# Performance work log

Hardware: AMD Instinct MI355X
Metric: run time of the kernel (lower is better)

Reference implementation:

```python
import math
import jax
import jax.numpy as jnp
from jax import lax
import numpy as np


D_MODEL = 2048
BATCH = 2
SEQ = 16384
DEPTH = 2

GRID_W = 64
CTX_LEN = 256
D_MIX = D_MODEL
S5_WIDTH = D_MIX // 4
POOL_WIDTH = D_MIX // 4
RWKV_WIDTH = D_MIX // 2
S5_GROUP = 16
S5_GROUPS = S5_WIDTH // S5_GROUP
S5_STATE = 64
POOL_WINDOWS = (2, 4, 8, 16)
POOL_GROUP = POOL_WIDTH // len(POOL_WINDOWS)
RWKV_HEAD = 64
RWKV_HEADS = RWKV_WIDTH // RWKV_HEAD
RWKV_LORA = 64
RWKV_CONV = 3
N_DIR = 2
IN_SIZES = (S5_WIDTH, S5_WIDTH, POOL_WIDTH, POOL_WIDTH, 3 * RWKV_WIDTH, RWKV_WIDTH, N_DIR * RWKV_LORA, N_DIR * RWKV_LORA)
IN_OFFSETS = tuple(int(s) for s in np.cumsum(IN_SIZES)[:-1])
D_IN = sum(IN_SIZES)
DEEPNORM_ALPHA = (2 * DEPTH) ** 0.25
DEEPNORM_BETA = (8 * DEPTH) ** -0.25
RWKV_DECAY_SCALE = 0.606531
S5_MAX_RE = -1e-4
ADALN_EPS = 1e-6
LN_EPS = 1e-5
GN_EPS = 64e-5
L2_EPS = 1e-12
F32 = jnp.float32


def _layernorm(x, eps):
    x = x.astype(F32)
    mu = jnp.mean(x, axis=-1, keepdims=True)
    var = jnp.mean(jnp.square(x - mu), axis=-1, keepdims=True)
    return (x - mu) * lax.rsqrt(var + eps)


def _modulation(cond, w_ada, b_ada):
    m = jax.nn.silu(cond.astype(F32)) @ w_ada + b_ada
    return jnp.split(m, 3, axis=-1)


def _split_in(z):
    return jnp.split(z, IN_OFFSETS, axis=-1)


def _short_conv(z, w):
    n = z.shape[1]
    pad = w.shape[0] // 2
    zp = jnp.pad(z.astype(F32), ((0, 0), (pad, pad), (0, 0)))
    out = zp[:, 0:n] * w[0]
    for i in range(1, w.shape[0]):
        out = out + zp[:, i:i + n] * w[i]
    return out


def _s5_discretize(lam_re, lam_im, log_step):
    lam = lax.complex(jnp.minimum(lam_re.astype(F32), S5_MAX_RE), lam_im.astype(F32))
    step = jnp.exp(log_step.astype(F32))[..., None]
    log_lam_bar = lam * step
    b_scale = (jnp.exp(log_lam_bar) - 1.0) / lam
    return log_lam_bar, b_scale


def _s5_scan(bu, log_lam_bar, x0, reverse):
    n = bu.shape[0]
    first = n - 1 if reverse else 0
    bu = bu.at[first].add(jnp.exp(log_lam_bar) * x0)
    counts = jnp.ones((n, 1, 1, 1), F32)

    def combine(earlier, later):
        n_e, b_e = earlier
        n_l, b_l = later
        return n_e + n_l, jnp.exp(log_lam_bar * n_l) * b_e + b_l

    _, states = lax.associative_scan(combine, (counts, bu), reverse=reverse)
    return states


def _s5_states(u, init_states, log_lam_bar, b_scale, b_re, b_im):
    bsz, n, _ = u.shape
    ug = u.astype(F32).reshape(bsz, n, S5_GROUPS, S5_GROUP)
    bu = lax.complex(jnp.einsum('bngi,gpi->nbgp', ug, b_re.astype(F32)),
                     jnp.einsum('bngi,gpi->nbgp', ug, b_im.astype(F32)))
    return [_s5_scan(b_scale[d] * bu, log_lam_bar[d], init_states[d], reverse=(d == 1)) for d in range(N_DIR)]


def _s5_readout(u, states, c_re, c_im, d_skip, w_glu, b_glu):
    u = u.astype(F32)
    bsz, n, _ = u.shape
    y = d_skip * u
    for d in range(N_DIR):
        y_d = (jnp.einsum('nbgp,gip->bngi', states[d].real, c_re[d])
               - jnp.einsum('nbgp,gip->bngi', states[d].imag, c_im[d]))
        y = y + y_d.reshape(bsz, n, S5_WIDTH)
    y = jax.nn.gelu(y)
    return y * jax.nn.sigmoid(y @ w_glu + b_glu)


def _box_mean(z, w, axis):
    n = z.shape[axis]
    lo_off = w // 2
    idx = jnp.arange(n)
    lo = jnp.clip(idx - lo_off, 0, n - 1)
    hi = jnp.clip(idx - lo_off + w - 1, 0, n - 1)
    cs = jnp.cumsum(z, axis=axis)
    cs = jnp.concatenate([jnp.zeros_like(lax.slice_in_dim(cs, 0, 1, axis=axis)), cs], axis=axis)
    total = jnp.take(cs, hi + 1, axis=axis) - jnp.take(cs, lo, axis=axis)
    shape = [1] * z.ndim
    shape[axis] = n
    cnt = (hi - lo + 1).astype(z.dtype).reshape(shape)
    return total / cnt


def _pool_branch(u, w_pool, pool_scale, on_grid):
    u = u.astype(F32)
    bsz, n, _ = u.shape
    outs = []
    for g, (ug, win) in enumerate(zip(jnp.split(u, len(POOL_WINDOWS), axis=-1), POOL_WINDOWS)):
        if on_grid:
            rows = n // GRID_W
            grid = ug.reshape(bsz, rows, GRID_W, POOL_GROUP)
            m = _box_mean(_box_mean(grid, win, 1), win, 2).reshape(bsz, n, POOL_GROUP)
        else:
            m = _box_mean(ug, win, 1)
        outs.append((m - ug) @ w_pool[g])
    return jnp.concatenate(outs, axis=-1) * pool_scale


def _rwkv_scan(s0, r, w, k, v, kk, kka, reverse, want_out):
    def step(s, inp):
        w_t, k_t, v_t, kk_t, kka_t = inp[:5]
        s_kk = jnp.einsum('bhvk,bhk->bhv', s, kk_t)
        s = (s * w_t[:, :, None, :] - s_kk[..., None] * kka_t[:, :, None, :]
             + v_t[..., None] * k_t[:, :, None, :])
        if want_out:
            return s, jnp.einsum('bhvk,bhk->bhv', s, inp[5])
        return s, None

    xs = (w, k, v, kk, kka) + ((r,) if want_out else ())
    s_fin, o = lax.scan(step, s0, tuple(jnp.moveaxis(t, 1, 0) for t in xs), reverse=reverse)
    return s_fin, (jnp.moveaxis(o, 0, 1) if want_out else None)


def _rwkv_sequence(rkv, w_codes, a_codes, init_states, w0, w2, a0, a2, k_k, k_a, r_k, gn_w, gn_b, want_out):
    bsz, n = rkv.shape[:2]

    def heads(t):
        return t.astype(F32).reshape(bsz, n, RWKV_HEADS, RWKV_HEAD)

    r, k, v = (heads(t) for t in jnp.split(rkv, 3, axis=-1))
    kk = k * k_k.reshape(RWKV_HEADS, RWKV_HEAD)
    kk = kk / jnp.maximum(jnp.sqrt(jnp.sum(jnp.square(kk), axis=-1, keepdims=True)), L2_EPS)
    k_a_h = k_a.reshape(RWKV_HEADS, RWKV_HEAD)
    w_codes = w_codes.astype(F32).reshape(bsz, n, N_DIR, RWKV_LORA)
    a_codes = a_codes.astype(F32).reshape(bsz, n, N_DIR, RWKV_LORA)
    finals = []
    o_sum = 0.0
    k_sum = 0.0
    for d in range(N_DIR):
        w = heads(jnp.exp(-RWKV_DECAY_SCALE * jax.nn.sigmoid(w0[d] + jnp.tanh(w_codes[:, :, d]) @ w2[d])))
        a = heads(jax.nn.sigmoid(a0[d] + a_codes[:, :, d] @ a2[d]))
        k_d = k * (1.0 + (a - 1.0) * k_a_h)
        s_fin, o = _rwkv_scan(init_states[d], r, w, k_d, v, kk, kk * a, reverse=(d == 1), want_out=want_out)
        finals.append(s_fin)
        if want_out:
            o_sum = o_sum + o
            k_sum = k_sum + k_d
    if not want_out:
        return None, finals
    mu = jnp.mean(o_sum, axis=-1, keepdims=True)
    var = jnp.mean(jnp.square(o_sum - mu), axis=-1, keepdims=True)
    on = ((o_sum - mu) * lax.rsqrt(var + GN_EPS)).reshape(bsz, n, RWKV_WIDTH) * gn_w + gn_b
    bonus = jnp.sum(r * k_sum * r_k, axis=-1, keepdims=True) * v
    return on + bonus.reshape(bsz, n, RWKV_WIDTH), finals


def _merge(ys, gates, w_out):
    return jnp.concatenate([y * jax.nn.silu(g.astype(F32)) for y, g in zip(ys, gates)], axis=-1) @ w_out


def _layer(x, xc, c, c_ctx, w_ada, b_ada, w_in, conv_rkv, s5_lam_re, s5_lam_im, s5_log_step,
           s5_b_re, s5_b_im, s5_c_re, s5_c_im, s5_d, w_glu, b_glu, w_pool, pool_scale,
           rwkv_w0, rwkv_w2, rwkv_a0, rwkv_a2, rwkv_k_k, rwkv_k_a, rwkv_r_k, gn_w, gn_b,
           w_out, ln_g, ln_b, ctx_out):
    bsz = x.shape[0]
    shift, scale, gate = _modulation(c, w_ada, b_ada)
    shift_c, scale_c, gate_c = _modulation(c_ctx, w_ada, b_ada)
    h = _layernorm(x, ADALN_EPS) * (1.0 + scale[:, None]) + shift[:, None]
    hc = _layernorm(xc, ADALN_EPS) * (1.0 + scale_c) + shift_c
    s5_u, s5_g, pool_u, pool_g, rkv, rwkv_g, w_codes, a_codes = _split_in(h @ w_in)
    s5_uc, s5_gc, pool_uc, pool_gc, rkv_c, rwkv_gc, w_codes_c, a_codes_c = _split_in(hc @ w_in)

    log_lam_bar, b_scale = _s5_discretize(s5_lam_re, s5_lam_im, s5_log_step)
    zero_s5 = jnp.zeros((bsz, S5_GROUPS, S5_STATE), jnp.complex64)
    st_c = _s5_states(s5_uc, (zero_s5, zero_s5), log_lam_bar, b_scale, s5_b_re, s5_b_im)
    st = _s5_states(s5_u, (st_c[0][-1], st_c[1][0]), log_lam_bar, b_scale, s5_b_re, s5_b_im)
    y_s5 = _s5_readout(s5_u, st, s5_c_re, s5_c_im, s5_d, w_glu, b_glu)

    y_pool = _pool_branch(pool_u, w_pool, pool_scale, on_grid=True)

    rwkv_p = (rwkv_w0, rwkv_w2, rwkv_a0, rwkv_a2, rwkv_k_k, rwkv_k_a, rwkv_r_k, gn_w, gn_b)
    zero_rw = jnp.zeros((bsz, RWKV_HEADS, RWKV_HEAD, RWKV_HEAD), F32)
    y_rwkv_c, fin_c = _rwkv_sequence(_short_conv(rkv_c, conv_rkv), w_codes_c, a_codes_c,
                                     (zero_rw, zero_rw), *rwkv_p, want_out=ctx_out)
    y_rwkv, _ = _rwkv_sequence(_short_conv(rkv, conv_rkv), w_codes, a_codes, fin_c, *rwkv_p, want_out=True)

    out = _merge((y_s5, y_pool, y_rwkv), (s5_g, pool_g, rwkv_g), w_out)
    x_new = _layernorm(DEEPNORM_ALPHA * x + gate[:, None] * out, LN_EPS) * ln_g + ln_b

    xc_new = None
    if ctx_out:
        y_s5_c = _s5_readout(s5_uc, st_c, s5_c_re, s5_c_im, s5_d, w_glu, b_glu)
        y_pool_c = _pool_branch(pool_uc, w_pool, pool_scale, on_grid=False)
        out_c = _merge((y_s5_c, y_pool_c, y_rwkv_c), (s5_gc, pool_gc, rwkv_gc), w_out)
        xc_new = _layernorm(DEEPNORM_ALPHA * xc + gate_c * out_c, LN_EPS) * ln_g + ln_b
    return x_new, xc_new


def setup_inputs(seed: int = 0) -> dict:
    key = jax.random.key(seed)
    ks = iter(jax.random.split(key, 40))
    L = DEPTH

    def nrm(shape, s):
        return jax.random.normal(next(ks), shape, F32) * s

    x = nrm((BATCH, SEQ, D_MODEL), 1.0)
    c = nrm((BATCH, D_MODEL), 1.0)
    ctx = nrm((BATCH, CTX_LEN, D_MODEL), 1.0)
    c_ctx = nrm((D_MODEL,), 1.0)
    w_ada = nrm((L, D_MODEL, 3 * D_MODEL), 0.5 * D_MODEL ** -0.5)
    b_ada = nrm((L, 3 * D_MODEL), 0.02)
# ... rest of the reference not shown
```

## Files before the change

kernel.hip:

```cpp
#include <hip/hip_runtime.h>
#include <hip/hip_cooperative_groups.h>
#include <cstdio>
namespace cg = cooperative_groups;

typedef unsigned short bf16_t;
typedef _Float16 h16;
using bf16x8 = __attribute__((ext_vector_type(8))) _Float16;
using f32x4 = __attribute__((ext_vector_type(4))) float;
using h16x4 = __attribute__((ext_vector_type(4))) _Float16;
using h16x8 = __attribute__((ext_vector_type(8))) _Float16;

#define DEV __device__ __forceinline__

constexpr int D = 2048, NLAT = 32768, MTOT = 33280, ZR = 3072, ZC = 3328;
constexpr int NTHREADS = 512;
constexpr int LDS_BYTES = 147456;
constexpr float ALPHA = 1.41421356237f;
constexpr float DECAY_SCALE = 0.606531f;

constexpr size_t al256(size_t x) { return (x + 255) & ~size_t(255); }
constexpr size_t ARR = (size_t)MTOT * 1024;
constexpr size_t OFF_MODS = 0;
constexpr size_t OFF_S5F = al256(OFF_MODS + 2 * 3 * 6144 * 4);
constexpr size_t OFF_PREC = al256(OFF_S5F + (size_t)2 * 32 * 65 * 2 * 64 * 8);
// ... 426 lines not shown
    }
  }
#pragma unroll
  for (int i = 0; i < 4; ++i)
#pragma unroll
    for (int jn = 0; jn < NT; ++jn) epi(i * 16 + fr, n0 + jn * 16 + fq * 4, acc[i][jn]);
}

struct S5P { float ar, ai, br, bi; };
DEV S5P s5_params(const Params& p, const Ctx& cx, int l, int d, int g, int lane) {
  int idx = ((l * 2 + d) * 32 + g) * 64 + lane;
  float lr = fminf(p.s5_lam_re[idx], -1e-4f), li = p.s5_lam_im[idx];
  float step = expf(p.s5_log_step[(l * 2 + d) * 32 + g]);
  float xr = lr * step, xi = li * step;
  float e = expf(xr), cs = cosf(xi), sn = sinf(xi);
  S5P r;
  r.ar = e * cs; r.ai = e * sn;
  float sh = sinf(0.5f * xi);
  float nr = expm1f(xr) * cs - 2.f * sh * sh, ni = e * sn;
  float inv = 1.f / (lr * lr + li * li);
  r.br = (nr * lr + ni * li) * inv;
  r.bi = (ni * lr - nr * li) * inv;
  return r;
}

DEV void s5_load_u(const h16* zrest, int rowbase, int g, char* ulds, int lane) {
#pragma unroll
  for (int i = 0; i < 8; ++i) {
    int e = i * 64 + lane;
    int r = e >> 1, hf = e & 1;
    uint4 v = *(const uint4*)(zrest + (size_t)(rowbase + r) * ZR + g * 16 + hf * 8);
    *(uint4*)(ulds + r * 32 + hf * 16) = v;
  }
  lds_fence();
}

DEV int s5_rowbase(int b, int c) { return c == 0 ? NLAT + b * 256 : b * 16384 + (c - 1) * 256; }

DEV void s5_pass1_unit(const Params& p, const Ctx& cx, int l, int unit, char* wl, int lane) {
  int c = unit % 65, bg = unit / 65, g = bg & 31, b = bg >> 5;
  const h16* zrest = (const h16*)(p.ws + OFF_ZREST);
  float2* F = (float2*)(p.ws + OFF_S5F);
  s5_load_u(zrest, s5_rowbase(b, c), g, wl, lane);
  float Br[16], Bi[16];
  {
    const float* pr = p.s5_b_re + ((size_t)(l * 32 + g) * 64 + lane) * 16;
    const float* pi = p.s5_b_im + ((size_t)(l * 32 + g) * 64 + lane) * 16;
#pragma unroll
    for (int i = 0; i < 16; i += 4) {
      float4 a = *(const float4*)(pr + i), bq = *(const float4*)(pi + i);
      Br[i] = a.x; Br[i + 1] = a.y; Br[i + 2] = a.z; Br[i + 3] = a.w;
      Bi[i] = bq.x; Bi[i + 1] = bq.y; Bi[i + 2] = bq.z; Bi[i + 3] = bq.w;
    }
  }
  S5P pf = s5_params(p, cx, l, 0, g, lane), pb = s5_params(p, cx, l, 1, g, lane);
  float xr = 0, xi = 0, yr = 0, yi = 0, pwr = 1.f, pwi = 0.f;
#pragma unroll 4
  for (int t = 0; t < 256; ++t) {
    h16x8 u0 = *(const h16x8*)(wl + t * 32), u1 = *(const h16x8*)(wl + t * 32 + 16);
    float br = 0, bi = 0;
#pragma unroll
    for (int i = 0; i < 8; ++i) { float u = (float)u0[i]; br = fmaf(u, Br[i], br); bi = fmaf(u, Bi[i], bi); }
#pragma unroll
    for (int i = 0; i < 8; ++i) { float u = (float)u1[i]; br = fmaf(u, Br[8 + i], br); bi = fmaf(u, Bi[8 + i], bi); }
    float vr = pf.br * br - pf.bi * bi, vi = pf.br * bi + pf.bi * br;
    float nxr = pf.ar * xr - pf.ai * xi + vr, nxi = pf.ar * xi + pf.ai * xr + vi;
    xr = nxr; xi = nxi;
    float wr_ = pb.br * br - pb.bi * bi, wi_ = pb.br * bi + pb.bi * br;
    yr += pwr * wr_ - pwi * wi_; yi += pwr * wi_ + pwi * wr_;
    float npr = pwr * pb.ar - pwi * pb.ai, npi = pwr * pb.ai + pwi * pb.ar;
    pwr = npr; pwi = npi;
  }
  size_t fi = (((size_t)(b * 32 + g) * 65 + c) * 2) * 64 + lane;
  F[fi] = make_float2(xr, xi);
  F[fi + 64] = make_float2(yr, yi);
}

DEV void s5_pass3_unit(const Params& p, const Ctx& cx, int l, int unit, char* wl, int lane) {
  int c = unit % 65, bg = unit / 65, g = bg & 31, b = bg >> 5;
  const int fr = lane & 15, fq = lane >> 4;
  const h16* zrest = (const h16*)(p.ws + OFF_ZREST);
  const float2* F = (const float2*)(p.ws + OFF_S5F);
  float* S5Y = (float*)(p.ws + OFF_S5Y);
  const int rowbase = s5_rowbase(b, c);
  char* ulds = wl;
  char* tile = wl + 8192;
  s5_load_u(zrest, rowbase, g, ulds, lane);
  float Br[16], Bi[16];
  {
    const float* pr = p.s5_b_re + ((size_t)(l * 32 + g) * 64 + lane) * 16;
    const float* pi = p.s5_b_im + ((size_t)(l * 32 + g) * 64 + lane) * 16;
#pragma unroll
    for (int i = 0; i < 16; i += 4) {
      float4 a = *(const float4*)(pr + i), bq = *(const float4*)(pi + i);
      Br[i] = a.x; Br[i + 1] = a.y; Br[i + 2] = a.z; Br[i + 3] = a.w;
      Bi[i] = bq.x; Bi[i + 1] = bq.y; Bi[i + 2] = bq.z; Bi[i + 3] = bq.w;
    }
  }
  const float dsk = p.s5_d[(size_t)l * 512 + g * 16 + fr];
  const size_t fbase = ((size_t)(b * 32 + g) * 65) * 2 * 64 + lane;
#pragma unroll 1
  for (int d = 0; d < 2; ++d) {
    S5P pp = s5_params(p, cx, l, d, g, lane);
    float qr = pp.ar, qi = pp.ai;
#pragma unroll
    for (int i = 0; i < 8; ++i) { float t = qr * qr - qi * qi; qi = 2.f * qr * qi; qr = t; }
    float xr = 0, xi = 0;
    if (d == 0) {
      for (int cc = 0; cc < c; ++cc) {
        float2 f = F[fbase + (size_t)(cc * 2 + 0) * 64];
        float t = qr * xr - qi * xi + f.x; xi = qr * xi + qi * xr + f.y; xr = t;
      }
    } else if (c > 0) {
      float2 f0 = F[fbase + (size_t)(0 * 2 + 1) * 64];
      xr = f0.x; xi = f0.y;
      for (int cc = 64; cc > c; --cc) {
        float2 f = F[fbase + (size_t)(cc * 2 + 1) * 64];
        float t = qr * xr - qi * xi + f.x; xi = qr * xi + qi * xr + f.y; xr = t;
      }
    }
    bf16x8 chi[4], clo[4];
    {
      const float* cr = p.s5_c_re + ((size_t)((l * 2 + d) * 32 + g) * 16 + fr) * 64;
      const float* ci = p.s5_c_im + ((size_t)((l * 2 + d) * 32 + g) * 16 + fr) * 64;
#pragma unroll
      for (int ks = 0; ks < 4; ++ks) {
        float4 a = *(const float4*)(cr + ks * 16 + fq * 4), bq = *(const float4*)(ci + ks * 16 + fq * 4);
        float vals[8] = {a.x, -bq.x, a.y, -bq.y, a.z, -bq.z, a.w, -bq.w};
#pragma unroll
        for (int j = 0; j < 8; ++j) {
          h16 hh = (h16)vals[j];
          chi[ks][j] = hh;
          clo[ks][j] = (h16)(vals[j] - (float)hh);
        }
      }
    }
#pragma unroll 1
    for (int sb = 0; sb < 16; ++sb) {
      const int sub = d == 0 ? sb : 15 - sb;
#pragma unroll 4
      for (int q = 0; q < 16; ++q) {
        const int tt = d == 0 ? q : 15 - q;
        const int t = sub * 16 + tt;
        h16x8 u0 = *(const h16x8*)(ulds + t * 32), u1 = *(const h16x8*)(ulds + t * 32 + 16);
        float br = 0, bi = 0;
#pragma unroll
        for (int i = 0; i < 8; ++i) { float u = (float)u0[i]; br = fmaf(u, Br[i], br); bi = fmaf(u, Bi[i], bi); }
#pragma unroll
        for (int i = 0; i < 8; ++i) { float u = (float)u1[i]; br = fmaf(u, Br[8 + i], br); bi = fmaf(u, Bi[8 + i], bi); }
        float vr = pp.br * br - pp.bi * bi, vi = pp.br * bi + pp.bi * br;
        float nxr = pp.ar * xr - pp.ai * xi + vr, nxi = pp.ar * xi + pp.ai * xr + vi;
        xr = nxr; xi = nxi;
        h16x2 hv2 = {(h16)xr, (h16)xi};
        float lr_ = xr - (float)hv2[0], li_ = xi - (float)hv2[1];
        *(unsigned*)(tile + tt * 272 + lane * 4) = __builtin_bit_cast(unsigned, hv2);
        *(unsigned*)(tile + 4352 + tt * 272 + lane * 4) = pack_bf2(lr_, li_);
      }
      lds_fence();
      f32x4 acc = f32x4{0.f, 0.f, 0.f, 0.f};
#pragma unroll
      for (int ks = 0; ks < 4; ++ks) {
        bf16x8 ah = *(const bf16x8*)(tile + fr * 272 + ks * 64 + fq * 16);
        bf16x8 alo = *(const bf16x8*)(tile + 4352 + fr * 272 + ks * 64 + fq * 16);
        acc = __builtin_amdgcn_mfma_f32_16x16x32_f16(ah, chi[ks], acc, 0, 0, 0);
        acc = __builtin_amdgcn_mfma_f32_16x16x32_f16(alo, chi[ks], acc, 0, 0, 0);
        acc = __builtin_amdgcn_mfma_f32_16x16x32_f16(ah, clo[ks], acc, 0, 0, 0);
      }
      lds_fence();
#pragma unroll
      for (int r = 0; r < 4; ++r) {
        int tl = sub * 16 + fq * 4 + r;
        float* yp = S5Y + (size_t)(rowbase + tl) * 512 + g * 16 + fr;
        if (d == 0) {
          float u = (float)*(const h16*)(ulds + tl * 32 + fr * 2);
          *yp = acc[r] + dsk * u;
        } else {
          *yp = gelu_f(*yp + acc[r]);
        }
      }
    }
  }
}

DEV void prep_item(const Params& p, const Ctx& cx, int l, int item, char* smem) {
  const int tile = item >> 2, q = item & 3;
  const int row0 = tile * 64;
  const int tid = cx.tid;
  const h16* zc = (const h16*)(p.ws + OFF_REG2);
  h16* SC = (h16*)(p.ws + OFF_SCAN);
  const char* wt = p.ws + OFF_WT + (size_t)l * WT_SIZE;
  {
    const int d = q >> 1, isA = q & 1;
    const int coff = isA ? 3200 + d * 64 : 3072 + d * 64;
    int tok = tid >> 3, c8 = tid & 7;
    h16x8 cv = *(const h16x8*)(zc + (size_t)(row0 + tok) * ZC + coff + c8 * 8);
    float f[8];
#pragma unroll
    for (int j = 0; j < 8; ++j) { f[j] = (float)cv[j]; if (!isA) f[j] = tanh_f(f[j]); }
    uint4 o;
    o.x = pack_bf2(f[0], f[1]); o.y = pack_bf2(f[2], f[3]); o.z = pack_bf2(f[4], f[5]); o.w = pack_bf2(f[6], f[7]);
    *(uint4*)(smem + tok * 144 + c8 * 16) = o;
    __syncthreads();
    const bf16_t* Bt = (const bf16_t*)(wt + (isA ? WT_A2 : WT_W2)) + (size_t)d * 1024 * 64;
    const float* biasw = p.rwkv_w0 + (size_t)(l * 2 + d) * 1024;
    const float* biasa = p.rwkv_a0 + (size_t)(l * 2 + d) * 1024;
    h16* dst = SC + (size_t)(isA ? 4 + d : 6 + d) * ARR;
#pragma unroll 1
    for (int hf = 0; hf < 2; ++hf) small_gemm<64, 4>(p, cx, smem, 144, Bt, (tid >> 6) * 128 + hf * 64, [&](int m, int n, f32x4 v) {
      float4 bbw = *(const float4*)(biasw + n), bba = *(const float4*)(biasa + n);
      float4 bb = isA ? bba : bbw;
      float r0 = sigmoid_f(v[0] + bb.x), r1 = sigmoid_f(v[1] + bb.y), r2 = sigmoid_f(v[2] + bb.z), r3 = sigmoid_f(v[3] + bb.w);
      if (!isA) { r0 = __expf(-DECAY_SCALE * r0); r1 = __expf(-DECAY_SCALE * r1); r2 = __expf(-DECAY_SCALE * r2); r3 = __expf(-DECAY_SCALE * r3); }
      h16x4 o4 = {(h16)r0, (h16)r1, (h16)r2, (h16)r3};
      *(h16x4*)(dst + (size_t)(row0 + m) * 1024 + n) = o4;
    });
  }
  {
    const float* cw = p.conv_rkv + (size_t)l * 3 * 3072;
    const int grp = tid & 7, hh = (tid >> 3) & 3;
    const int c0 = (4 * q + hh) * 64 + grp * 8;
    float cwt[3][3][8];
#pragma unroll
    for (int s = 0; s < 3; ++s)
#pragma unroll
      for (int tp = 0; tp < 3; ++tp)
#pragma unroll
        for (int j = 0; j < 8; j += 4) {
          float4 a = *(const float4*)(cw + tp * 3072 + s * 1024 + c0 + j);
          cwt[s][tp][j] = a.x; cwt[s][tp][j + 1] = a.y; cwt[s][tp][j + 2] = a.z; cwt[s][tp][j + 3] = a.w;
        }
    float kkw[8];
#pragma unroll
    for (int j = 0; j < 8; j += 4) {
      float4 kq = *(const float4*)(p.rwkv_k_k + (size_t)l * 1024 + c0 + j);
      kkw[j] = kq.x; kkw[j + 1] = kq.y; kkw[j + 2] = kq.z; kkw[j + 3] = kq.w;
    }
#pragma unroll 1
    for (int it = 0; it < 4; ++it) {
      const int tok = (tid >> 5) + it * 16;
      const int row = row0 + tok;
      bool hasp, hasn;
      if (row < NLAT) { hasp = (row & 16383) != 0; hasn = (row & 16383) != 16383; }
      else { hasp = (row & 255) != 0; hasn = (row & 255) != 255; }
      const size_t off = (size_t)row * 1024 + c0;
      const h16* zp = zc + (size_t)row * ZC + c0;
      const h16* zpp = hasp ? zp - ZC : zp;
      const h16* zpn = hasn ? zp + ZC : zp;
      h16x8 cur[3], prv[3], nxt[3];
#pragma unroll
      for (int s = 0; s < 3; ++s) { cur[s] = *(const h16x8*)(zp + s * 1024); prv[s] = *(const h16x8*)(zpp + s * 1024); nxt[s] = *(const h16x8*)(zpn + s * 1024); }
      const float fp = hasp ? 1.f : 0.f, fn = hasn ? 1.f : 0.f;
      float kv[8];
#pragma unroll
      for (int s = 0; s < 3; ++s) {
        h16x8 o;
#pragma unroll
        for (int j = 0; j < 8; ++j) {
          float ov = cwt[s][0][j] * (fp * (float)prv[s][j]) + cwt[s][1][j] * (float)cur[s][j] + cwt[s][2][j] * (fn * (float)nxt[s][j]);
          o[j] = (h16)ov;
          if (s == 1) kv[j] = ov;
        }
        *(h16x8*)(SC + (size_t)s * ARR + off) = o;
      }
      float kk[8], ss = 0;
#pragma unroll
      for (int j = 0; j < 8; ++j) { kk[j] = kv[j] * kkw[j]; ss += kk[j] * kk[j]; }
      ss = allreduce8(ss);
      float inv = rcp_f(fmaxf(sqrtf(ss), 1e-12f));
      h16x8 o;
#pragma unroll
      for (int j = 0; j < 8; ++j) o[j] = (h16)(kk[j] * inv);
      *(h16x8*)(SC + 3 * ARR + off) = o;
    }
  }
}

DEV void phase_prep(const Params& p, const Ctx& cx0, int l, char* smem) {
  const int NPREP = 520 * 4, NS5 = 520;
  const Ctx& cx_ = cx0;
  for (int item = cx_.bid; item < NPREP + NS5; item += cx_.nblk) {
    __syncthreads();
    Ctx cx = cx0; asm volatile("" : "+v"(cx.tid));
    const int lane = cx.tid & 63, wid = cx.tid >> 6;
#ifndef NO_PREPITEM
    if (item < NPREP) prep_item(p, cx, l, item, smem);
    else
#endif
#ifndef NO_S5P1
      s5_pass1_unit(p, cx, l, (item - NPREP) * 8 + wid, smem + wid * 8192, lane);
#else
    {}
#endif
  }
}

typedef unsigned u2v __attribute__((ext_vector_type(2)));
struct RG { u2v w, a, kk, k, r; h16 v; };

constexpr int RW_NSLOT = 8, RW_SLOTB = 5760;
constexpr int RW_FLAGS = RW_NSLOT * RW_SLOTB;
constexpr int RW_NG = 16640 / 4;
typedef float f4v __attribute__((ext_vector_type(4)));

#define RW_RLO(gq, rlo)                                                            \
  {                                                                                \
    const int gg = (gq) < RW_NG ? (gq) : RW_NG - 1;                                \
    const int q0_ = gg * 4;                                                        \
    const int isl = q0_ >= 256;                                                    \
    const int base_ = isl ? b * 16384 : NLAT + b * 256;                            \
    const int t0_ = isl ? q0_ - 256 : q0_;                                         \
    const int last_ = isl ? 16383 : 255;                                           \
    rlo = base_ + (d ? last_ - t0_ - 3 : t0_);                                     \
  }

DEV void rwkv_helper(const Params& p, const Ctx& cx, int l, int unit, int lane, char* ring) {
  const int d = unit & 1, h = (unit >> 1) & 15, b = unit >> 5;
  const int j = lane >> 4, s = lane & 15;
  const h16* SC = (const h16*)(p.ws + OFF_SCAN);
  const char* pR = (const char*)(SC + 0 * ARR + h * 64);
  const char* pK = (const char*)(SC + 1 * ARR + h * 64);
  const char* pV = (const char*)(SC + 2 * ARR + h * 64);
  const char* pKK = (const char*)(SC + 3 * ARR + h * 64);
  const char* pA = (const char*)(SC + (size_t)(4 + d) * ARR + h * 64);
  const char* pW = (const char*)(SC + (size_t)(6 + d) * ARR + h * 64);
  const int jm = d ? 3 - j : j;
  const unsigned vo0 = (unsigned)(jm * 2048 + s * 8);
  f4v ka4, om4;
  {
    float4 t = *(const float4*)(p.rwkv_k_a + (size_t)l * 1024 + h * 64 + 4 * s);
    ka4 = f4v{t.x, t.y, t.z, t.w};
    om4 = 1.f - ka4;
  }
  struct RGH { u2v w, a, kk, k, r, v; };
  RGH q0, q1, q2, q3, q4, q5, q6, q7;
  const unsigned wofs = (unsigned)(j * 256 + s * 16);
  const unsigned vwofs = (unsigned)(5120 + j * 128 + s * 8);
  LAS3 volatile int* pflag = (LAS3 volatile int*)(ring + RW_FLAGS);
  LAS3 volatile int* cflag = (LAS3 volatile int*)(ring + RW_FLAGS + 64);
  int cmin = 0;
#define CV4(uv) __builtin_convertvector(__builtin_bit_cast(h16x4, uv), f4v)
#define RH_LOAD(q, gq)                                                             \
  {                                                                                \
    int rlo; RW_RLO(gq, rlo);                                                      \
    unsigned vo = vo0; asm volatile("" : "+v"(vo));                                \
    const size_t off = (size_t)rlo * 2048;                                         \
    q.w = *(const u2v*)(pW + off + vo); q.a = *(const u2v*)(pA + off + vo);        \
    q.kk = *(const u2v*)(pKK + off + vo); q.k = *(const u2v*)(pK + off + vo);      \
    q.r = *(const u2v*)(pR + off + vo); q.v = *(const u2v*)(pV + off + vo);        \
  }
#define RH_STEP(q, gq)                                                             \
  {                                                                                \
    if ((gq) >= RW_NSLOT && cmin < (gq) - RW_NSLOT + 1) {                          \
      do {                                                                         \
        const int c0_ = cflag[0], c1_ = cflag[1], c2_ = cflag[2], c3_ = cflag[3];  \
        cmin = __builtin_amdgcn_readfirstlane(min(min(c0_, c1_), min(c2_, c3_)));  \
        if (cmin < (gq) - RW_NSLOT + 1) __builtin_amdgcn_s_sleep(1);               \
      } while (cmin < (gq) - RW_NSLOT + 1);                                        \
    }                                                                              \
    asm volatile("" ::: "memory");                                                 \
    char* sl = ring + ((gq) % RW_NSLOT) * RW_SLOTB;                                \
    const f4v a_ = CV4(q.a), kk_ = CV4(q.kk);                                      \
    *(f4v*)(sl + 0 * 1024 + wofs) = CV4(q.w);                                      \
    *(f4v*)(sl + 1 * 1024 + wofs) = kk_;                                           \
    *(f4v*)(sl + 2 * 1024 + wofs) = kk_ * a_;                                      \
    *(f4v*)(sl + 3 * 1024 + wofs) = CV4(q.k) * (a_ * ka4 + om4);                   \
    *(f4v*)(sl + 4 * 1024 + wofs) = CV4(q.r);                                      \
    *(u2v*)(sl + vwofs) = q.v;                                                     \
    asm volatile("s_waitcnt lgkmcnt(0)" ::: "memory");     \
    *pflag = (gq) + 1;                                                             \
  }
  RH_LOAD(q0, 0); RH_LOAD(q1, 1); RH_LOAD(q2, 2); RH_LOAD(q3, 3); RH_LOAD(q4, 4); RH_LOAD(q5, 5); RH_LOAD(q6, 6); RH_LOAD(q7, 7);
#pragma unroll 1
  for (int g = 0; g < RW_NG; g += 8) {
    RH_STEP(q0, g); RH_LOAD(q0, g + 8); __builtin_amdgcn_sched_barrier(0);
    RH_STEP(q1, g + 1); RH_LOAD(q1, g + 9); __builtin_amdgcn_sched_barrier(0);
    RH_STEP(q2, g + 2); RH_LOAD(q2, g + 10); __builtin_amdgcn_sched_barrier(0);
    RH_STEP(q3, g + 3); RH_LOAD(q3, g + 11); __builtin_amdgcn_sched_barrier(0);
    RH_STEP(q4, g + 4); RH_LOAD(q4, g + 12); __builtin_amdgcn_sched_barrier(0);
    RH_STEP(q5, g + 5); RH_LOAD(q5, g + 13); __builtin_amdgcn_sched_barrier(0);
    RH_STEP(q6, g + 6); RH_LOAD(q6, g + 14); __builtin_amdgcn_sched_barrier(0);
    RH_STEP(q7, g + 7); RH_LOAD(q7, g + 15); __builtin_amdgcn_sched_barrier(0);
  }
#undef RH_LOAD
#undef RH_STEP
#undef CV4
}

DEV void rwkv_consumer(const Params& p, const Ctx& cx, int l, int task, int lane, const char* ring, int widx) {
  const int unit = task >> 4, d = unit & 1, h = (unit >> 1) & 15, b = unit >> 5;
  const int j = lane >> 4, s = lane & 15;
  const int myrow = (task & 15) * 4 + j;
  char* pO = (char*)((h16*)(p.ws + OFF_REG2) + (size_t)d * ARR + h * 64);
  const int sm = d ? 3 - (s & 3) : (s & 3);
  const unsigned vov0 = (unsigned)(sm * 2048 + myrow * 2);
  const unsigned rofs = (unsigned)(s * 16);
  const unsigned vrofs = (unsigned)(5120 + myrow * 2);
  LAS3 volatile int* pflag = (LAS3 volatile int*)(ring + RW_FLAGS);
  LAS3 volatile int* cflag = (LAS3 volatile int*)(ring + RW_FLAGS + 64) + widx;
  f4v S = {0.f, 0.f, 0.f, 0.f};
  int pseen = 0, slotc = 0;
#pragma unroll 1
  for (int g = 0; g < RW_NG; ++g) {
    if (pseen <= g) {
      do {
        pseen = __builtin_amdgcn_readfirstlane(*pflag);
        if (pseen <= g) __builtin_amdgcn_s_sleep(1);
      } while (pseen <= g);
    }
    asm volatile("" ::: "memory");
    const char* sl = ring + slotc * RW_SLOTB;
    float dres[4];
#pragma unroll
    for (int u = 0; u < 4; ++u) {
      const f4v w_ = *(const f4v*)(sl + 0 * 1024 + u * 256 + rofs);
      const f4v kk_ = *(const f4v*)(sl + 1 * 1024 + u * 256 + rofs);
      const f4v kka_ = *(const f4v*)(sl + 2 * 1024 + u * 256 + rofs);
      const f4v kd_ = *(const f4v*)(sl + 3 * 1024 + u * 256 + rofs);
      const f4v r_ = *(const f4v*)(sl + 4 * 1024 + u * 256 + rofs);
      const float vj = (float)*(const h16*)(sl + u * 128 + vrofs);
      const f4v pd = S * kk_;
      const float d1 = allreduce16((pd.x + pd.y) + (pd.z + pd.w));
      S = S * w_ + kd_ * vj;
      S = S - kka_ * d1;
      const f4v pe = S * r_;
      dres[u] = (pe.x + pe.y) + (pe.z + pe.w);
    }
    asm volatile("s_waitcnt lgkmcnt(0)" ::: "memory");
    *cflag = g + 1;
    {
      int rlo; RW_RLO(g, rlo);
      unsigned vov = vov0; asm volatile("" : "+v"(vov));
      const bool p1_ = (s & 1) != 0, p2_ = (s & 2) != 0;
      const float a_ = (p1_ ? dres[1] : dres[0]) + dpp_mov<0xB1>(p1_ ? dres[0] : dres[1]);
      const float b_ = (p1_ ? dres[3] : dres[2]) + dpp_mov<0xB1>(p1_ ? dres[2] : dres[3]);
      float val = (p2_ ? b_ : a_) + dpp_mov<0x4E>(p2_ ? a_ : b_);
      val += dpp_mov<0x124>(val);
      val += dpp_mov<0x128>(val);
      *(h16*)(pO + (size_t)rlo * 2048 + vov) = (h16)val;
    }
    slotc = (slotc == RW_NSLOT - 1) ? 0 : slotc + 1;
  }
}
#undef RW_RLO

DEV void phase_scan(const Params& p, const Ctx& cx, int l, char* smem) {
  const int lane = cx.tid & 63, wid = __builtin_amdgcn_readfirstlane(cx.tid >> 6);
  for (int slot = cx.bid; slot < 256; slot += cx.nblk) {
    __syncthreads();
    if (wid == 4 && lane < 8) *(LAS3 volatile int*)(smem + RW_FLAGS + (lane == 0 ? 0 : 64 + (lane & 3) * 4)) = 0;
    __syncthreads();
    const int unit = slot & 63;
#ifndef NO_RWKV
    if (wid < 4) rwkv_consumer(p, cx, l, (unit << 4) | ((slot >> 6) << 2) | wid, lane, smem, wid);
    else if (wid == 4) rwkv_helper(p, cx, l, unit, lane, smem);
#endif
  }
  if (wid >= 5) {
    char* wl = smem + 49152 + (wid - 5) * 17408;
    for (int u = cx.bid * 3 + (wid - 5); u < 2 * 32 * 65; u += cx.nblk * 3) {
      if (l == 1 && (u % 65) == 0) continue;
#ifndef NO_S5P3
      s5_pass3_unit(p, cx, l, u, wl, lane);
#endif
    }
  }
}

DEV void pool_item(const Params& p, const Ctx& cx, int l, int item, char* smem) {
  const int tid = cx.tid;
  const h16* zrest = (const h16*)(p.ws + OFF_ZREST);
  bf16_t* ym = (bf16_t*)(p.ws + OFF_YM);
  const char* wt = p.ws + OFF_WT + (size_t)l * WT_SIZE;
  float* V = (float*)smem;
  char* At = smem + 43008;
  int g, rowout0, Lseq, p0, rlo, rhi, rstride, rowsrc0;
  if (item < 2048) {
    g = item & 3; int r = (item >> 2) & 255, b = item >> 10;
    int w = 2 << g;
    rlo = max(r - w / 2, 0); rhi = min(r + w / 2 - 1, 255);
    rowsrc0 = b * 16384; rstride = 64;
    rowout0 = b * 16384 + r * 64; Lseq = 64; p0 = 0;
  } else {
    int it = item - 2048;
    g = it & 3; int tq = (it >> 2) & 3, b = it >> 4;
    rlo = 0; rhi = 0; rowsrc0 = NLAT + b * 256; rstride = 0;
    rowout0 = NLAT + b * 256 + tq * 64; Lseq = 256; p0 = tq * 64;
  }
  const int w = 2 << g;
  const float invr = 1.f / (float)(rhi - rlo + 1);
  for (int unit = tid; unit < 80 * 16; unit += NTHREADS) {
    int lp = unit >> 4, ch8 = unit & 15;
    int pos = p0 - 8 + lp;
    float acc[8] = {0, 0, 0, 0, 0, 0, 0, 0};
    if (pos >= 0 && pos < Lseq) {
      const h16* bp = zrest + (size_t)(rowsrc0 + pos) * ZR + 1024 + g * 128 + ch8 * 8;
      const int nr = rhi - rlo + 1;
      for (int k0 = 0; k0 < nr; k0 += 4) {
        h16x8 v[4]; float wv[4];
#pragma unroll
        for (int i = 0; i < 4; ++i) {
          const int kk_ = min(k0 + i, nr - 1);
          wv[i] = (k0 + i < nr) ? 1.f : 0.f;
          v[i] = *(const h16x8*)(bp + (size_t)((rlo + kk_) * rstride) * ZR);
        }
#pragma unroll
        for (int i = 0; i < 4; ++i)
#pragma unroll
          for (int j = 0; j < 8; ++j) acc[j] += wv[i] * (float)v[i][j];
      }
    }
    float* vp = V + lp * 132 + ch8 * 8;
#pragma unroll
    for (int j = 0; j < 8; ++j) vp[j] = acc[j] * invr;
  }
  __syncthreads();
  for (int unit = tid; unit < 64 * 16; unit += NTHREADS) {
    int c = unit >> 4, ch8 = unit & 15;
    int pos = p0 + c;
    int lo = max(pos - w / 2, 0), hi = min(pos + w / 2 - 1, Lseq - 1);
    float acc[8] = {0, 0, 0, 0, 0, 0, 0, 0};
    for (int pp = lo; pp <= hi; ++pp) {
      const float* vp = V + (pp - p0 + 8) * 132 + ch8 * 8;
#pragma unroll
      for (int j = 0; j < 8; ++j) acc[j] += vp[j];
    }
    float invc = 1.f / (float)(hi - lo + 1);
    h16x8 uc = *(const h16x8*)(zrest + (size_t)(rowout0 + c) * ZR + 1024 + g * 128 + ch8 * 8);
    uint4 o;
    o.x = pack_bf2(acc[0] * invc - (float)uc[0], acc[1] * invc - (float)uc[1]);
    o.y = pack_bf2(acc[2] * invc - (float)uc[2], acc[3] * invc - (float)uc[3]);
    o.z = pack_bf2(acc[4] * invc - (float)uc[4], acc[5] * invc - (float)uc[5]);
    o.w = pack_bf2(acc[6] * invc - (float)uc[6], acc[7] * invc - (float)uc[7]);
    *(uint4*)(At + c * 272 + ch8 * 16) = o;
  }
  __syncthreads();
  const bf16_t* Bt = (const bf16_t*)(wt + WT_POOL) + (size_t)g * 128 * 128;
  const float* ps = p.pool_scale + (size_t)l * 512 + g * 128;
  small_gemm<128, 1>(p, cx, At, 272, Bt, (tid >> 6) * 16, [&](int m, int n, f32x4 v) {
    int row = rowout0 + m;
    float4 sc = *(const float4*)(ps + n);
    h16x4 gt = *(const h16x4*)(zrest + (size_t)row * ZR + 1536 + g * 128 + n);
    uint2 o;
    o.x = pack_bf2(v[0] * sc.x * silu_f((float)gt[0]), v[1] * sc.y * silu_f((float)gt[1]));
    o.y = pack_bf2(v[2] * sc.z * silu_f((float)gt[2]), v[3] * sc.w * silu_f((float)gt[3]));
    *(uint2*)(ym + (size_t)row * D + 512 + g * 128 + n) = o;
  });
}

DEV void glu_item(const Params& p, const Ctx& cx, int l, int tile, char* smem) {
  const int tid = cx.tid;
  const int row0 = tile * 64;
  const float* S5Y = (const float*)(p.ws + OFF_S5Y);
  const h16* zrest = (const h16*)(p.ws + OFF_ZREST);
  bf16_t* ym = (bf16_t*)(p.ws + OFF_YM);
  const char* wt = p.ws + OFF_WT + (size_t)l * WT_SIZE;
#pragma unroll
  for (int it = 0; it < 8; ++it) {
    int unit = tid + it * NTHREADS;
    int r = unit >> 6, c8 = unit & 63;
    const float* sp = S5Y + (size_t)(row0 + r) * 512 + c8 * 8;
    float4 a = *(const float4*)sp, bq = *(const float4*)(sp + 4);
    uint4 o;
    o.x = pack_bf2(a.x, a.y); o.y = pack_bf2(a.z, a.w); o.z = pack_bf2(bq.x, bq.y); o.w = pack_bf2(bq.z, bq.w);
    *(uint4*)(smem + r * 1040 + c8 * 16) = o;
  }
  __syncthreads();
  const bf16_t* Bt = (const bf16_t*)(wt + WT_GLU);
  const float* bg = p.b_glu + (size_t)l * 512;
  small_gemm<512, 4>(p, cx, smem, 1040, Bt, (tid >> 6) * 64, [&](int m, int n, f32x4 v) {
    int row = row0 + m;
    float4 y = *(const float4*)(S5Y + (size_t)row * 512 + n);
    float4 bb = *(const float4*)(bg + n);
    h16x4 gt = *(const h16x4*)(zrest + (size_t)row * ZR + 512 + n);
    uint2 o;
    o.x = pack_bf2(y.x * sigmoid_f(v[0] + bb.x) * silu_f((float)gt[0]), y.y * sigmoid_f(v[1] + bb.y) * silu_f((float)gt[1]));
    o.y = pack_bf2(y.z * sigmoid_f(v[2] + bb.z) * silu_f((float)gt[2]), y.w * sigmoid_f(v[3] + bb.w) * silu_f((float)gt[3]));
    *(uint2*)(ym + (size_t)row * D + n) = o;
  });
}

DEV void rwkvmerge_item(const Params& p, const Ctx& cx, int l, int tile) {
  const int tid = cx.tid;
  const int row0 = tile * 64;
  const h16* SC = (const h16*)(p.ws + OFF_SCAN);
  const h16* O = (const h16*)(p.ws + OFF_REG2);
  const h16* zrest = (const h16*)(p.ws + OFF_ZREST);
  bf16_t* ym = (bf16_t*)(p.ws + OFF_YM);
  const int grp = tid & 7, h = (tid >> 3) & 15;
  const int c0 = h * 64 + grp * 8;
  float pk[8], rk[8], gw[8], gb[8];
#pragma unroll
  for (int j = 0; j < 8; j += 4) {
    float4 t0 = *(const float4*)(p.rwkv_k_a + (size_t)l * 1024 + c0 + j), t1 = *(const float4*)(p.rwkv_r_k + (size_t)l * 1024 + c0 + j);
    float4 t2 = *(const float4*)(p.gn_w + (size_t)l * 1024 + c0 + j), t3 = *(const float4*)(p.gn_b + (size_t)l * 1024 + c0 + j);
    pk[j] = t0.x; pk[j + 1] = t0.y; pk[j + 2] = t0.z; pk[j + 3] = t0.w;
    rk[j] = t1.x; rk[j + 1] = t1.y; rk[j + 2] = t1.z; rk[j + 3] = t1.w;
    gw[j] = t2.x; gw[j + 1] = t2.y; gw[j + 2] = t2.z; gw[j + 3] = t2.w;
    gb[j] = t3.x; gb[j + 1] = t3.y; gb[j + 2] = t3.z; gb[j + 3] = t3.w;
  }
#pragma unroll 2
  for (int it = 0; it < 16; ++it) {
    const int tok = (tid >> 7) + it * 4;
    int row = row0 + tok;
    size_t off = (size_t)row * 1024 + c0;
    h16x8 of = *(const h16x8*)(O + off), ob = *(const h16x8*)(O + ARR + off);
    h16x8 r8 = *(const h16x8*)(SC + 0 * ARR + off), k8 = *(const h16x8*)(SC + 1 * ARR + off), v8 = *(const h16x8*)(SC + 2 * ARR + off);
    h16x8 af = *(const h16x8*)(SC + 4 * ARR + off), ab = *(const h16x8*)(SC + 5 * ARR + off);
    h16x8 gt = *(const h16x8*)(zrest + (size_t)row * ZR + 2048 + c0);
    float o[8], sm = 0;
#pragma unroll
    for (int j = 0; j < 8; ++j) { o[j] = (float)of[j] + (float)ob[j]; sm += o[j]; }
// ... 131 lines not shown
```

Measured before the change: 9.476 ms.

## Store RWKV ring operands in fp16, double-buffer consumer loads, drop S5 low-part MFMA

The RWKV helper now writes its ring-slot operands as packed fp16 instead of fp32, which halves the slot size and the LDS traffic per step. The consumer loads the next group from the ring while it computes the current one, using two register buffers. Its state update runs as v_fma_mix_f32 instructions that consume fp16 operands directly. Separately, the S5 pass-3 output GEMM no longer keeps the low-order residual of the state, which removes one MFMA and one LDS tile write per step at the cost of accuracy.

```diff
diff --git a/kernel.hip b/kernel.hip
--- a/kernel.hip
+++ b/kernel.hip
@@ -602,18 +602,14 @@
         float nxr = pp.ar * xr - pp.ai * xi + vr, nxi = pp.ar * xi + pp.ai * xr + vi;
         xr = nxr; xi = nxi;
         h16x2 hv2 = {(h16)xr, (h16)xi};
-        float lr_ = xr - (float)hv2[0], li_ = xi - (float)hv2[1];
         *(unsigned*)(tile + tt * 272 + lane * 4) = __builtin_bit_cast(unsigned, hv2);
-        *(unsigned*)(tile + 4352 + tt * 272 + lane * 4) = pack_bf2(lr_, li_);
       }
       lds_fence();
       f32x4 acc = f32x4{0.f, 0.f, 0.f, 0.f};
 #pragma unroll
       for (int ks = 0; ks < 4; ++ks) {
         bf16x8 ah = *(const bf16x8*)(tile + fr * 272 + ks * 64 + fq * 16);
-        bf16x8 alo = *(const bf16x8*)(tile + 4352 + fr * 272 + ks * 64 + fq * 16);
         acc = __builtin_amdgcn_mfma_f32_16x16x32_f16(ah, chi[ks], acc, 0, 0, 0);
-        acc = __builtin_amdgcn_mfma_f32_16x16x32_f16(alo, chi[ks], acc, 0, 0, 0);
         acc = __builtin_amdgcn_mfma_f32_16x16x32_f16(ah, clo[ks], acc, 0, 0, 0);
       }
       lds_fence();
@@ -747,7 +743,7 @@
 typedef unsigned u2v __attribute__((ext_vector_type(2)));
 struct RG { u2v w, a, kk, k, r; h16 v; };
 
-constexpr int RW_NSLOT = 8, RW_SLOTB = 5760;
+constexpr int RW_NSLOT = 8, RW_SLOTB = 3072;
 constexpr int RW_FLAGS = RW_NSLOT * RW_SLOTB;
 constexpr int RW_NG = 16640 / 4;
 typedef float f4v __attribute__((ext_vector_type(4)));
@@ -783,8 +779,8 @@
   }
   struct RGH { u2v w, a, kk, k, r, v; };
   RGH q0, q1, q2, q3, q4, q5, q6, q7;
-  const unsigned wofs = (unsigned)(j * 256 + s * 16);
-  const unsigned vwofs = (unsigned)(5120 + j * 128 + s * 8);
+  const unsigned wofs = (unsigned)(j * 128 + s * 8);
+  const unsigned vwofs = (unsigned)(2560 + j * 128 + s * 8);
   LAS3 volatile int* pflag = (LAS3 volatile int*)(ring + RW_FLAGS);
   LAS3 volatile int* cflag = (LAS3 volatile int*)(ring + RW_FLAGS + 64);
   int cmin = 0;
@@ -810,11 +806,12 @@
     asm volatile("" ::: "memory");                                                 \
     char* sl = ring + ((gq) % RW_NSLOT) * RW_SLOTB;                                \
     const f4v a_ = CV4(q.a), kk_ = CV4(q.kk);                                      \
-    *(f4v*)(sl + 0 * 1024 + wofs) = CV4(q.w);                                      \
-    *(f4v*)(sl + 1 * 1024 + wofs) = kk_;                                           \
-    *(f4v*)(sl + 2 * 1024 + wofs) = kk_ * a_;                                      \
-    *(f4v*)(sl + 3 * 1024 + wofs) = CV4(q.k) * (a_ * ka4 + om4);                   \
-    *(f4v*)(sl + 4 * 1024 + wofs) = CV4(q.r);                                      \
+    const f4v kka_ = kk_ * a_, kd_ = CV4(q.k) * (a_ * ka4 + om4);                  \
+    *(u2v*)(sl + 0 * 512 + wofs) = q.w;                                            \
+    *(u2v*)(sl + 1 * 512 + wofs) = q.kk;                                           \
+    *(u2v*)(sl + 2 * 512 + wofs) = __builtin_bit_cast(u2v, __builtin_convertvector(kka_, h16x4)); \
+    *(u2v*)(sl + 3 * 512 + wofs) = __builtin_bit_cast(u2v, __builtin_convertvector(kd_, h16x4));  \
+    *(u2v*)(sl + 4 * 512 + wofs) = q.r;                                            \
     *(u2v*)(sl + vwofs) = q.v;                                                     \
     asm volatile("s_waitcnt lgkmcnt(0)" ::: "memory");     \
     *pflag = (gq) + 1;                                                             \
@@ -843,53 +840,86 @@
   char* pO = (char*)((h16*)(p.ws + OFF_REG2) + (size_t)d * ARR + h * 64);
   const int sm = d ? 3 - (s & 3) : (s & 3);
   const unsigned vov0 = (unsigned)(sm * 2048 + myrow * 2);
-  const unsigned rofs = (unsigned)(s * 16);
-  const unsigned vrofs = (unsigned)(5120 + myrow * 2);
+  const unsigned rofs = (unsigned)(s * 8);
+  const unsigned vrofs = (unsigned)(2560 + myrow * 2);
   LAS3 volatile int* pflag = (LAS3 volatile int*)(ring + RW_FLAGS);
   LAS3 volatile int* cflag = (LAS3 volatile int*)(ring + RW_FLAGS + 64) + widx;
-  f4v S = {0.f, 0.f, 0.f, 0.f};
-  int pseen = 0, slotc = 0;
+  float S0 = 0.f, S1 = 0.f, S2 = 0.f, S3 = 0.f;
+  int pseen = 0;
+  struct GD { u2v w[4], kk[4], kka[4], kd[4], r[4]; unsigned v[4]; };
+  GD A, B;
+#define RC_WAIT(gq) { if (pseen <= (gq)) { do { pseen = __builtin_amdgcn_readfirstlane(*pflag); if (pseen <= (gq)) __builtin_amdgcn_s_sleep(1); } while (pseen <= (gq)); } asm volatile("" ::: "memory"); }
+#define RC_LOAD(G, gq)                                                             \
+  {                                                                                \
+    const char* sl = ring + ((gq) % RW_NSLOT) * RW_SLOTB;                          \
+    _Pragma("unroll") for (int u = 0; u < 4; ++u) {                                \
+      G.w[u] = *(const u2v*)(sl + 0 * 512 + u * 128 + rofs);                       \
+      G.kk[u] = *(const u2v*)(sl + 1 * 512 + u * 128 + rofs);                      \
+      G.kka[u] = *(const u2v*)(sl + 2 * 512 + u * 128 + rofs);                     \
+      G.kd[u] = *(const u2v*)(sl + 3 * 512 + u * 128 + rofs);                      \
+      G.r[u] = *(const u2v*)(sl + 4 * 512 + u * 128 + rofs);                       \
+      G.v[u] = *(const unsigned short*)(sl + u * 128 + vrofs);                     \
+    }                                                                              \
+  }
+#define RC_COMP(G, gq)                                                             \
+  {                                                                                \
+    float dres[4];                                                                 \
+    _Pragma("unroll") for (int u = 0; u < 4; ++u) {                                \
+      float pa, pb;                                                                \
+      asm("v_fma_mix_f32 %0, %2, %6, 0 op_sel:[0,0,0] op_sel_hi:[0,1,0]\n\t"       \
+          "v_fma_mix_f32 %1, %4, %7, 0 op_sel:[0,0,0] op_sel_hi:[0,1,0]\n\t"       \
+          "v_fma_mix_f32 %0, %3, %6, %0 op_sel:[0,1,0] op_sel_hi:[0,1,0]\n\t"      \
+          "v_fma_mix_f32 %1, %5, %7, %1 op_sel:[0,1,0] op_sel_hi:[0,1,0]"          \
+          : "=&v"(pa), "=&v"(pb) : "v"(S0), "v"(S1), "v"(S2), "v"(S3), "v"(G.kk[u].x), "v"(G.kk[u].y)); \
+      const float d1 = allreduce16(pa + pb);                                       \
+      float ea, eb, t0, t1, t2, t3;                                                \
+      asm("v_fma_mix_f32 %6, %18, %12, 0 op_sel:[0,0,0] op_sel_hi:[1,1,0]\n\t"     \
+          "v_fma_mix_f32 %7, %18, %12, 0 op_sel:[0,1,0] op_sel_hi:[1,1,0]\n\t"     \
+          "v_fma_mix_f32 %8, %18, %13, 0 op_sel:[0,0,0] op_sel_hi:[1,1,0]\n\t"     \
+          "v_fma_mix_f32 %9, %18, %13, 0 op_sel:[0,1,0] op_sel_hi:[1,1,0]\n\t"     \
+          "v_fma_mix_f32 %0, %0, %10, %6 op_sel:[0,0,0] op_sel_hi:[0,1,0]\n\t"     \
+          "v_fma_mix_f32 %1, %1, %10, %7 op_sel:[0,1,0] op_sel_hi:[0,1,0]\n\t"     \
+          "v_fma_mix_f32 %2, %2, %11, %8 op_sel:[0,0,0] op_sel_hi:[0,1,0]\n\t"     \
+          "v_fma_mix_f32 %3, %3, %11, %9 op_sel:[0,1,0] op_sel_hi:[0,1,0]\n\t"     \
+          "v_fma_mix_f32 %0, -%19, %14, %0 op_sel:[0,0,0] op_sel_hi:[0,1,0]\n\t"   \
+          "v_fma_mix_f32 %1, -%19, %14, %1 op_sel:[0,1,0] op_sel_hi:[0,1,0]\n\t"   \
+          "v_fma_mix_f32 %2, -%19, %15, %2 op_sel:[0,0,0] op_sel_hi:[0,1,0]\n\t"   \
+          "v_fma_mix_f32 %3, -%19, %15, %3 op_sel:[0,1,0] op_sel_hi:[0,1,0]\n\t"   \
+          "v_fma_mix_f32 %4, %0, %16, 0 op_sel:[0,0,0] op_sel_hi:[0,1,0]\n\t"      \
+          "v_fma_mix_f32 %5, %2, %17, 0 op_sel:[0,0,0] op_sel_hi:[0,1,0]\n\t"      \
+          "v_fma_mix_f32 %4, %1, %16, %4 op_sel:[0,1,0] op_sel_hi:[0,1,0]\n\t"     \
+          "v_fma_mix_f32 %5, %3, %17, %5 op_sel:[0,1,0] op_sel_hi:[0,1,0]"         \
+          : "+v"(S0), "+v"(S1), "+v"(S2), "+v"(S3), "=&v"(ea), "=&v"(eb), "=&v"(t0), "=&v"(t1), "=&v"(t2), "=&v"(t3) \
+          : "v"(G.w[u].x), "v"(G.w[u].y), "v"(G.kd[u].x), "v"(G.kd[u].y), "v"(G.kka[u].x), "v"(G.kka[u].y),           \
+            "v"(G.r[u].x), "v"(G.r[u].y), "v"(G.v[u]), "v"(d1));                   \
+      dres[u] = ea + eb;     \
+    }                                                                              \
+    asm volatile("" ::: "memory");                                                 \
+    *cflag = (gq) + 1;     \
+    {                                                                              \
+      int rlo; RW_RLO(gq, rlo);                                                    \
+      unsigned vov = vov0; asm volatile("" : "+v"(vov));                           \
+        \
+      const bool p1_ = (s & 1) != 0, p2_ = (s & 2) != 0;                           \
+      const float a_ = (p1_ ? dres[1] : dres[0]) + dpp_mov<0xB1>(p1_ ? dres[0] : dres[1]); \
+      const float b_ = (p1_ ? dres[3] : dres[2]) + dpp_mov<0xB1>(p1_ ? dres[2] : dres[3]); \
+      float val = (p2_ ? b_ : a_) + dpp_mov<0x4E>(p2_ ? a_ : b_);                  \
+      val += dpp_mov<0x124>(val);                                                  \
+      val += dpp_mov<0x128>(val);                                                  \
+      *(h16*)(pO + (size_t)rlo * 2048 + vov) = (h16)val;                           \
+    }                                                                              \
+  }
+  RC_WAIT(0); RC_LOAD(A, 0);
 #pragma unroll 1
-  for (int g = 0; g < RW_NG; ++g) {
-    if (pseen <= g) {
-      do {
-        pseen = __builtin_amdgcn_readfirstlane(*pflag);
-        if (pseen <= g) __builtin_amdgcn_s_sleep(1);
-      } while (pseen <= g);
-    }
-    asm volatile("" ::: "memory");
-    const char* sl = ring + slotc * RW_SLOTB;
-    float dres[4];
-#pragma unroll
-    for (int u = 0; u < 4; ++u) {
-      const f4v w_ = *(const f4v*)(sl + 0 * 1024 + u * 256 + rofs);
-      const f4v kk_ = *(const f4v*)(sl + 1 * 1024 + u * 256 + rofs);
-      const f4v kka_ = *(const f4v*)(sl + 2 * 1024 + u * 256 + rofs);
-      const f4v kd_ = *(const f4v*)(sl + 3 * 1024 + u * 256 + rofs);
-      const f4v r_ = *(const f4v*)(sl + 4 * 1024 + u * 256 + rofs);
-      const float vj = (float)*(const h16*)(sl + u * 128 + vrofs);
-      const f4v pd = S * kk_;
-      const float d1 = allreduce16((pd.x + pd.y) + (pd.z + pd.w));
-      S = S * w_ + kd_ * vj;
-      S = S - kka_ * d1;
-      const f4v pe = S * r_;
-      dres[u] = (pe.x + pe.y) + (pe.z + pe.w);
-    }
-    asm volatile("s_waitcnt lgkmcnt(0)" ::: "memory");
-    *cflag = g + 1;
-    {
-      int rlo; RW_RLO(g, rlo);
-      unsigned vov = vov0; asm volatile("" : "+v"(vov));
-      const bool p1_ = (s & 1) != 0, p2_ = (s & 2) != 0;
-      const float a_ = (p1_ ? dres[1] : dres[0]) + dpp_mov<0xB1>(p1_ ? dres[0] : dres[1]);
-      const float b_ = (p1_ ? dres[3] : dres[2]) + dpp_mov<0xB1>(p1_ ? dres[2] : dres[3]);
-      float val = (p2_ ? b_ : a_) + dpp_mov<0x4E>(p2_ ? a_ : b_);
-      val += dpp_mov<0x124>(val);
-      val += dpp_mov<0x128>(val);
-      *(h16*)(pO + (size_t)rlo * 2048 + vov) = (h16)val;
-    }
-    slotc = (slotc == RW_NSLOT - 1) ? 0 : slotc + 1;
-  }
+  for (int g = 0; g < RW_NG; g += 2) {
+    RC_WAIT(g + 1); RC_LOAD(B, g + 1);
+    RC_COMP(A, g);
+    if (g + 2 < RW_NG) { RC_WAIT(g + 2); RC_LOAD(A, g + 2); }
+    RC_COMP(B, g + 1);
+  }
+#undef RC_WAIT
+#undef RC_LOAD
+#undef RC_COMP
 }
 #undef RW_RLO
 
@@ -906,7 +936,7 @@
 #endif
   }
   if (wid >= 5) {
-    char* wl = smem + 49152 + (wid - 5) * 17408;
+    char* wl = smem + 32768 + (wid - 5) * 17408;
     for (int u = cx.bid * 3 + (wid - 5); u < 2 * 32 * 65; u += cx.nblk * 3) {
       if (l == 1 && (u % 65) == 0) continue;
 #ifndef NO_S5P3
```

Result: faster. 8.685 ms (-8.3%).
